# Kernel tuning notes

Hardware: AMD Instinct MI355X
Metric: run time of the kernel (lower is better)

## Reference

```python
"""Hybrid parallel-head-group backbone layer for a diffusion / flow-matching generator.

Latent tokens x (BATCH, SEQ, D_MODEL) lie on a flattened grid of width GRID_W
(row = t // GRID_W, col = t % GRID_W). Context tokens ctx (BATCH, CTX_LEN, D_MODEL)
form an un-noised prefix that runs through the same layer weights and is modulated
by the learned constant c_ctx (D_MODEL,) instead of the per-sample condition
c (BATCH, D_MODEL).

Each layer:
  1. macaron half-step SwiGLU FFN (pre-RMSNorm, adaLN shift/scale/gate, residual 1/2)
  2. token mixing: pre-RMSNorm + adaLN, ONE combined input projection whose columns
     are split into two head groups:
       A) multi-scale centred pooling mixer (PoolFormer style): 4 channel groups with
          window 2/4/8/16 (w x w box on the latent grid, w on the context sequence),
          pool(u) - u, per-group linear map, per-channel scale
       B) bidirectional S5 diagonal complex state-space mixer: 32 groups of 16 channels,
          each group driving a 64-dim complex state (MIMO), ZOH discretisation,
          associative scans per direction; latent scans start from the final context
          state of the same direction; output Re(C h_fwd) + Re(C h_bwd) + D u, GELU, GLU
     outputs concatenated -> ONE output projection -> adaLN-gated residual
  3. macaron half-step SwiGLU FFN
Final RMSNorm. Returns the latent stream (BATCH, SEQ, D_MODEL).
"""
import math
import jax, jax.numpy as jnp
from jax import lax
import numpy as np

D_MODEL = 1024
BATCH = 2
SEQ = 8192
DEPTH = 1

GRID_W = 64
CTX_LEN = 256
MIX_WIDTH = D_MODEL
POOL_WIDTH = MIX_WIDTH // 2
S5_WIDTH = MIX_WIDTH - POOL_WIDTH
POOL_WINDOWS = (2, 4, 8, 16)
N_POOL_GROUPS = len(POOL_WINDOWS)
POOL_CH = POOL_WIDTH // N_POOL_GROUPS
S5_GROUP = 16
S5_GROUPS = S5_WIDTH // S5_GROUP
S5_STATE = 64
D_FF = 2816
N_MOD = 9
EPS = 1e-6
DT_MIN = 1e-3
DT_MAX = 1e-1


def rmsnorm(x, g):
    xf = x.astype(jnp.float32)
    y = xf * lax.rsqrt(jnp.mean(xf * xf, axis=-1, keepdims=True) + EPS)
    return (y * g.astype(jnp.float32)).astype(x.dtype)


def modulate(h, shift, scale):
    return h * (1 + scale) + shift


def swiglu(h, w1, w3, w2):
    return (jax.nn.silu(h @ w1) * (h @ w3)) @ w2


def ffn_sublayer(x, g, shift, scale, gate, w1, w3, w2):
    h = modulate(rmsnorm(x, g), shift, scale)
    return x + 0.5 * gate * swiglu(h, w1, w3, w2)


def window_mean(v, w, axis):
    """Centred mean over w positions along `axis` (count excludes padding), cumulative-sum form."""
    n = v.shape[axis]
    lo = w // 2
    hi = w - 1 - lo
    t = np.arange(n)
    i_hi = np.clip(t + hi + 1, 0, n)
    i_lo = np.clip(t - lo, 0, n)
    vf = jnp.moveaxis(v.astype(jnp.float32), axis, 0)
    s = jnp.concatenate([jnp.zeros_like(vf[:1]), jnp.cumsum(vf, axis=0)], axis=0)
    cnt = (i_hi - i_lo).astype(np.float32).reshape((n,) + (1,) * (vf.ndim - 1))
    m = (s[i_hi] - s[i_lo]) / cnt
    return jnp.moveaxis(m, 0, axis).astype(v.dtype)


def pool_mixer(u, w_pool, scale, rows):
    """u: (B, L, POOL_WIDTH). rows=None -> plain 1D sequence (context); else latent grid (rows, GRID_W)."""
    bn, length, _ = u.shape
    ug = u.reshape(bn, length, N_POOL_GROUPS, POOL_CH)
    outs = []
    for k, w in enumerate(POOL_WINDOWS):
        v = ug[:, :, k]
        if rows is None:
            p = window_mean(v, w, 1)
        else:
            v2 = v.reshape(bn, rows, GRID_W, POOL_CH)
            p = window_mean(window_mean(v2, w, 1), w, 2).reshape(bn, length, POOL_CH)
        outs.append(p - v)
    d = jnp.stack(outs, axis=2)
    y = jnp.einsum('blkc,kcd->blkd', d, w_pool).reshape(bn, length, POOL_WIDTH)
    return y * scale


def s5_discretise(a_re, a_im, log_dt, b):
    """ZOH: Abar = exp(L dt), Bbar = (Abar - 1) / L * B. Returns (G,P), (G,P,16) complex."""
    lam = lax.complex(a_re.astype(jnp.float32), a_im.astype(jnp.float32))
    dt = jnp.exp(log_dt.astype(jnp.float32))[:, None]
    abar = jnp.exp(lam * dt)
    bbar = ((abar - 1) / lam)[..., None] * b
    return abar, bbar


def _ssm_combine(e1, e2):
    a1, b1 = e1
    a2, b2 = e2
    return a2 * a1, a2 * b1 + b2


def s5_scan(abar, bbar, u, h0, reverse):
    """u: (B, L, G, 16) real; h0: (B, G, P) complex or None. Returns states (B, L, G, P)."""
    bu = jnp.einsum('gpc,blgc->blgp', bbar, u.astype(jnp.float32).astype(jnp.complex64))
    if h0 is not None:
        edge = -1 if reverse else 0
        bu = bu.at[:, edge].add(abar * h0)
    a = jnp.broadcast_to(abar, bu.shape)
    _, h = lax.associative_scan(_ssm_combine, (a, bu), axis=1, reverse=reverse)
    return h


def s5_readout(h_f, h_b, u, c_f, c_b, d_skip, w_glu):
    bn, length = u.shape[:2]
    y = (jnp.einsum('gcp,blgp->blgc', c_f, h_f).real
         + jnp.einsum('gcp,blgp->blgc', c_b, h_b).real)
    y = y.reshape(bn, length, S5_WIDTH) + d_skip.astype(jnp.float32) * u.reshape(bn, length, S5_WIDTH).astype(jnp.float32)
    y = jax.nn.gelu(y)
    y = y * jax.nn.sigmoid(y @ w_glu.astype(jnp.float32))
    return y.astype(u.dtype)


def setup_inputs(seed: int = 0) -> dict:
    key = jax.random.key(seed)
    ks = jax.random.split(key, 24)
    f32 = jnp.float32
    D, F, G, P = D_MODEL, D_FF, S5_GROUPS, S5_STATE
    nrm = lambda k, shape, s: jax.random.normal(k, shape, f32) * s
    n_idx = jnp.arange(P, dtype=f32)
    log_dt = jax.random.uniform(ks[14], (DEPTH, 2, G), f32, math.log(DT_MIN), math.log(DT_MAX))
    return {
        "x": nrm(ks[0], (BATCH, SEQ, D), 1.0),
        "c": nrm(ks[1], (BATCH, D), 1.0),
        "ctx": nrm(ks[2], (BATCH, CTX_LEN, D), 1.0),
        "c_ctx": nrm(ks[3], (D,), 1.0),
        "norm_g": 1.0 + nrm(ks[4], (DEPTH, 3, D), 0.02),
        "w_ada": nrm(ks[5], (DEPTH, D, N_MOD * D), 0.5 * D ** -0.5),
        "b_ada": nrm(ks[6], (DEPTH, N_MOD * D), 0.01),
        "ffn_w1": nrm(ks[7], (DEPTH, 2, D, F), D ** -0.5),
        "ffn_w3": nrm(ks[8], (DEPTH, 2, D, F), D ** -0.5),
        "ffn_w2": nrm(ks[9], (DEPTH, 2, F, D), F ** -0.5),
        "w_in": nrm(ks[10], (DEPTH, D, MIX_WIDTH), D ** -0.5),
        "pool_w": nrm(ks[11], (DEPTH, N_POOL_GROUPS, POOL_CH, POOL_CH), POOL_CH ** -0.5),
        "pool_scale": 1.0 + nrm(ks[12], (DEPTH, POOL_WIDTH), 0.02),
        "s5_a_re": -0.5 + nrm(ks[13], (DEPTH, 2, G, P), 0.01),
        "s5_a_im": math.pi * n_idx + nrm(ks[15], (DEPTH, 2, G, P), 0.01),
        "s5_log_dt": log_dt,
        "s5_b_re": nrm(ks[16], (DEPTH, G, P, S5_GROUP), (2.0 * S5_GROUP) ** -0.5),
        "s5_b_im": nrm(ks[17], (DEPTH, G, P, S5_GROUP), (2.0 * S5_GROUP) ** -0.5),
        "s5_c_re": nrm(ks[18], (DEPTH, 2, G, S5_GROUP, P), (2.0 * P) ** -0.5),
        "s5_c_im": nrm(ks[19], (DEPTH, 2, G, S5_GROUP, P), (2.0 * P) ** -0.5),
        "s5_d": nrm(ks[20], (DEPTH, S5_WIDTH), 1.0),
        "s5_w_glu": nrm(ks[21], (DEPTH, S5_WIDTH, S5_WIDTH), S5_WIDTH ** -0.5),
        "w_out": nrm(ks[22], (DEPTH, MIX_WIDTH, D), MIX_WIDTH ** -0.5),
        "final_g": 1.0 + nrm(ks[23], (D,), 0.02),
    }


def reference(x, c, ctx, c_ctx, norm_g, w_ada, b_ada, ffn_w1, ffn_w3, ffn_w2, w_in,
              pool_w, pool_scale, s5_a_re, s5_a_im, s5_log_dt, s5_b_re, s5_b_im,
              s5_c_re, s5_c_im, s5_d, s5_w_glu, w_out, final_g):
    f32 = jnp.float32
    bn, length, _ = x.shape
    rows = length // GRID_W
    lc = ctx.shape[1]
    xl, xc = x, ctx
    for l in range(DEPTH):
        last = l == DEPTH - 1
        ml = jnp.split((jax.nn.silu(c) @ w_ada[l] + b_ada[l])[:, None, :], N_MOD, axis=-1)
        mc = jnp.split((jax.nn.silu(c_ctx) @ w_ada[l] + b_ada[l])[None, None, :], N_MOD, axis=-1)

        xl = ffn_sublayer(xl, norm_g[l, 0], ml[0], ml[1], ml[2], ffn_w1[l, 0], ffn_w3[l, 0], ffn_w2[l, 0])
        xc = ffn_sublayer(xc, norm_g[l, 0], mc[0], mc[1], mc[2], ffn_w1[l, 0], ffn_w3[l, 0], ffn_w2[l, 0])

        hl = modulate(rmsnorm(xl, norm_g[l, 1]), ml[3], ml[4]) @ w_in[l]
        hc = modulate(rmsnorm(xc, norm_g[l, 1]), mc[3], mc[4]) @ w_in[l]
        pool_in_l, s5_in_l = hl[..., :POOL_WIDTH], hl[..., POOL_WIDTH:]
        pool_in_c, s5_in_c = hc[..., :POOL_WIDTH], hc[..., POOL_WIDTH:]

        b_cplx = lax.complex(s5_b_re[l].astype(f32), s5_b_im[l].astype(f32))
        abar_f, bbar_f = s5_discretise(s5_a_re[l, 0], s5_a_im[l, 0], s5_log_dt[l, 0], b_cplx)
        abar_b, bbar_b = s5_discretise(s5_a_re[l, 1], s5_a_im[l, 1], s5_log_dt[l, 1], b_cplx)
        c_f = lax.complex(s5_c_re[l, 0].astype(f32), s5_c_im[l, 0].astype(f32))
        c_b = lax.complex(s5_c_re[l, 1].astype(f32), s5_c_im[l, 1].astype(f32))

        uc = s5_in_c.reshape(bn, lc, S5_GROUPS, S5_GROUP)
        ul = s5_in_l.reshape(bn, length, S5_GROUPS, S5_GROUP)
        hc_f = s5_scan(abar_f, bbar_f, uc, None, False)
        hc_b = s5_scan(abar_b, bbar_b, uc, None, True)
        hl_f = s5_scan(abar_f, bbar_f, ul, hc_f[:, -1], False)
        hl_b = s5_scan(abar_b, bbar_b, ul, hc_b[:, 0], True)

        mix_l = jnp.concatenate([
            pool_mixer(pool_in_l, pool_w[l], pool_scale[l], rows),
            s5_readout(hl_f, hl_b, ul, c_f, c_b, s5_d[l], s5_w_glu[l]),
        ], axis=-1) @ w_out[l]
        xl = xl + ml[5] * mix_l
        if not last:
            mix_c = jnp.concatenate([
                pool_mixer(pool_in_c, pool_w[l], pool_scale[l], None),
                s5_readout(hc_f, hc_b, uc, c_f, c_b, s5_d[l], s5_w_glu[l]),
            ], axis=-1) @ w_out[l]
            xc = xc + mc[5] * mix_c

        xl = ffn_sublayer(xl, norm_g[l, 2], ml[6], ml[7], ml[8], ffn_w1[l, 1], ffn_w3[l, 1], ffn_w2[l, 1])
        if not last:
            xc = ffn_sublayer(xc, norm_g[l, 2], mc[6], mc[7], mc[8], ffn_w1[l, 1], ffn_w3[l, 1], ffn_w2[l, 1])
    return rmsnorm(xl, final_g)
```

## Files before the change

kernel.hip:

```cpp
#include <hip/hip_runtime.h>
#include <hip/hip_cooperative_groups.h>
#include <cstdio>
#include <cstdint>
namespace cg = cooperative_groups;

#define LAS __attribute__((address_space(3)))
typedef unsigned short bf16_t;
typedef short bf16x8 __attribute__((ext_vector_type(8)));
typedef float f32x4 __attribute__((ext_vector_type(4)));
typedef float f32x2 __attribute__((ext_vector_type(2)));
typedef unsigned u32x4 __attribute__((ext_vector_type(4)));
typedef unsigned u32x2 __attribute__((ext_vector_type(2)));

__device__ __forceinline__ unsigned cvt_pk_bf16(float lo, float hi) { unsigned r; asm volatile("v_cvt_pk_bf16_f32 %0, %1, %2" : "=v"(r) : "v"(lo), "v"(hi)); return r; }
__device__ __forceinline__ float bf_lo(unsigned w) { return __builtin_bit_cast(float, w << 16); }
__device__ __forceinline__ float bf_hi(unsigned w) { return __builtin_bit_cast(float, w & 0xffff0000u); }
__device__ __forceinline__ float bf2f(bf16_t h) { return __builtin_bit_cast(float, ((unsigned)h) << 16); }
__device__ __forceinline__ float sigmoid_fast(float x) { return __builtin_amdgcn_rcpf(1.f + __expf(-x)); }
__device__ __forceinline__ float silu_fast(float x) { return x * sigmoid_fast(x); }
__device__ __forceinline__ float gelu_tanh(float x) { const float z = 1.5957691216057308f * (x + 0.044715f * x * x * x); return x * sigmoid_fast(z); }

namespace pg8 {
constexpr int BM = 256, BK = 64, HALF = 128, HTB = HALF * BK * 2, STAGE_BYTES = 8 * HTB, NXCD = 8, WGM = 8;
__host__ __device__ __forceinline__ int lds_byte(int r, int c) { const int st = (r >> 4) * 2 + (c >> 5), rr = r & 15, cc = c & 31, ob = rr * 64 + cc * 2; return st * 1024 + (ob ^ (((ob >> 9) & 1) << 5)); }
__host__ __device__ __forceinline__ void stage_rc(int b, int& R, int& C) { const int st = b / 1024, sb = b % 1024, swz = sb ^ (((sb >> 9) & 1) << 5); R = (st >> 1) * 16 + swz / 64; C = (st & 1) * 32 + (swz % 64) / 2; }
__host__ __device__ __forceinline__ int perm32(int rho) { const int n = rho >> 4, i = rho & 15; return 8 * (i >> 2) + 4 * n + (i & 3); }

struct Unit { int pm, pn, g; };
struct Gemm { const bf16_t* A; const bf16_t* Bt; int lda, ldb, K; size_t gsA, gsB; };

struct StaticOrder {
    int nM, nN, nwg, G, c;
    __device__ void init(int M, int N, int G_, int c_) { nM = M / BM; nN = N / BM; nwg = nM * nN; G = G_; c = c_; }
    __device__ bool next(int i, Unit& u) const {
        const long L = (long)i * G + c; if (L >= nwg) return false;
        int wgid = (int)L; { const int q = nwg / NXCD, r = nwg % NXCD, xcd = wgid % NXCD, off = wgid / NXCD; wgid = (xcd < r ? xcd * (q + 1) : r * (q + 1) + (xcd - r) * q) + off; }
        const int nig = WGM * nN, gid = wgid / nig, fm = gid * WGM, gsz = (nM - fm) < WGM ? (nM - fm) : WGM;
        u.pm = fm + ((wgid % nig) % gsz); u.pn = (wgid % nig) / gsz; u.g = 0; return true;
    }
};
struct GroupOrder {
    int nM, nN, ng, G, c;
    __device__ void init(int nM_, int nN_, int ng_, int G_, int c_) { nM = nM_; nN = nN_; ng = ng_; G = G_; c = c_; }
    __device__ bool next(int i, Unit& u) const {
        if (c >= G) return false;
        const long L = (long)i * G + c; if (L >= (long)ng * nM * nN) return false;
        const int per = nM * nN, l = (int)L; u.g = l / per; const int r = l % per; u.pm = r / nN; u.pn = r % nN; return true;
    }
};

template <class Epi, class Sched>
__device__ __forceinline__ void gemm_phase(LAS unsigned char* lds, const Gemm g, const Sched& S, const Epi& E) {
    int tid_ = threadIdx.x; asm volatile("" : "+v"(tid_));
    const int tid = tid_, wid = __builtin_amdgcn_readfirstlane(tid >> 6), lane = tid & 63, wr = wid >> 2, wc = wid & 3, fr = lane & 15, fq = lane >> 4;
    const int nt = g.K / BK;
    unsigned voffA[2], voffB[2];
#pragma unroll
    for (int i = 0; i < 2; ++i) { int R, C; stage_rc(tid * 16 + i * 8192, R, C); const int Rb = Epi::PERM ? ((R & ~31) + perm32(R & 31)) : R;
        voffA[i] = (unsigned)(R * g.lda + C) * 2u; voffB[i] = (unsigned)(Rb * g.ldb + C) * 2u; }
    const size_t kstep = (size_t)(BK * 2);
    const size_t hstepA = (size_t)HALF * g.lda * 2, hstepB = (size_t)HALF * g.ldb * 2;
    const size_t tstepA = 2 * hstepA, tstepB = 2 * hstepB;
    const unsigned ldsw = (unsigned)wid * 1024u;
    const int aoff = lds_byte(wr * 64 + fr, fq * 8), boff = lds_byte(wc * 32 + fr, fq * 8);
#define PG8_SA(b, h) (((b) * 2 + (h)) * HTB)
#define PG8_SB(b, h) ((4 + (b) * 2 + (h)) * HTB)
#define PG8_STAGE(bufoff, gbase, voff) do { _Pragma("unroll") for (int _i = 0; _i < 2; ++_i) \
        __builtin_amdgcn_global_load_lds((const unsigned*)((const char*)(gbase) + (voff)[_i]), (LAS unsigned*)(lds + (bufoff) + ldsw + _i * 8192), 16, 0, 0); } while (0)
#define PG8_LDA(dst, b, h) do { _Pragma("unroll") for (int m = 0; m < 4; ++m) _Pragma("unroll") for (int k = 0; k < 2; ++k) dst[m][k] = *(const LAS bf16x8*)(lds + PG8_SA(b, h) + aoff + m * 2048 + k * 1024); } while (0)
#define PG8_LDB(dst, b, h) do { _Pragma("unroll") for (int n = 0; n < 2; ++n) _Pragma("unroll") for (int k = 0; k < 2; ++k) dst[n][k] = *(const LAS bf16x8*)(lds + PG8_SB(b, h) + boff + n * 2048 + k * 1024); } while (0)
#define PG8_MMA(ai, bj, At, Bt) do { __builtin_amdgcn_s_setprio(1); _Pragma("unroll") for (int m = 0; m < 4; ++m) _Pragma("unroll") for (int n = 0; n < 2; ++n) _Pragma("unroll") for (int k = 0; k < 2; ++k) \
        acc[ai][bj][m][n] = __builtin_amdgcn_mfma_f32_16x16x32_bf16(Bt[n][k], At[m][k], acc[ai][bj][m][n], 0, 0, 0); __builtin_amdgcn_s_setprio(0); } while (0)
#define PG8_WAIT_V(n) asm volatile("s_waitcnt vmcnt(" #n ")" ::: "memory")
#define PG8_WAIT_L(n) asm volatile("s_waitcnt lgkmcnt(" #n ")" ::: "memory")
#define PG8_BAR __builtin_amdgcn_s_barrier()
#define PG8_SCHED __builtin_amdgcn_sched_barrier(0)
    Unit cur, nxt; int ui = 0;
    if (!S.next(0, cur)) return;
    f32x4 acc[2][2][4][2];
#pragma unroll
    for (int a = 0; a < 2; ++a)
#pragma unroll
        for (int b = 0; b < 2; ++b)
#pragma unroll
            for (int m = 0; m < 4; ++m)
#pragma unroll
                for (int n = 0; n < 2; ++n) acc[a][b][m][n] = (f32x4){0.f, 0.f, 0.f, 0.f};
    bf16x8 At[4][2], B0[2][2], B1[2][2];
    const char* cA = (const char*)(g.A + (size_t)cur.g * g.gsA) + (size_t)cur.pm * tstepA; const char* cB = (const char*)(g.Bt + (size_t)cur.g * g.gsB) + (size_t)cur.pn * tstepB;
    PG8_STAGE(PG8_SB(0, 0), cB, voffB); PG8_STAGE(PG8_SB(0, 1), cB + hstepB, voffB); PG8_STAGE(PG8_SA(0, 0), cA, voffA); PG8_STAGE(PG8_SA(0, 1), cA + hstepA, voffA);
    if (wr == 1) PG8_BAR;
    PG8_WAIT_V(2); PG8_BAR;
    PG8_STAGE(PG8_SB(1, 0), cB + kstep, voffB); PG8_STAGE(PG8_SA(1, 0), cA + kstep, voffA); PG8_STAGE(PG8_SB(1, 1), cB + hstepB + kstep, voffB);
    PG8_WAIT_V(6); PG8_BAR;
    for (;;) {
        const bool has_next = S.next(ui + 1, nxt);
        const char* nA = has_next ? (const char*)(g.A + (size_t)nxt.g * g.gsA) + (size_t)nxt.pm * tstepA : cA;
        const char* nB = has_next ? (const char*)(g.Bt + (size_t)nxt.g * g.gsB) + (size_t)nxt.pn * tstepB : cB;
        for (int t = 0; t < nt; t += 2) {
            const bool last = (t == nt - 2);
            const char* a1 = cA + (size_t)(t + 1) * kstep;
            const char* a2 = last ? nA : cA + (size_t)(t + 2) * kstep; const char* b2 = last ? nB : cB + (size_t)(t + 2) * kstep;
            const char* a3 = a2 + kstep; const char* b3 = b2 + kstep;
            PG8_LDB(B0, 0, 0); PG8_LDB(B1, 0, 1); PG8_SCHED; PG8_LDA(At, 0, 0); PG8_STAGE(PG8_SA(1, 1), a1 + hstepA, voffA);
            PG8_WAIT_V(8); PG8_WAIT_L(0); PG8_BAR; PG8_MMA(0, 0, At, B0); PG8_MMA(0, 1, At, B1); PG8_BAR; PG8_SCHED;
            PG8_LDA(At, 0, 1); PG8_STAGE(PG8_SB(0, 0), b2, voffB); PG8_STAGE(PG8_SB(0, 1), b2 + hstepB, voffB); PG8_STAGE(PG8_SA(0, 0), a2, voffA);
            PG8_WAIT_V(8); PG8_WAIT_L(0); PG8_BAR; PG8_MMA(1, 0, At, B0); PG8_MMA(1, 1, At, B1); PG8_BAR; PG8_SCHED;
            PG8_LDB(B0, 1, 0); PG8_LDB(B1, 1, 1); PG8_SCHED; PG8_LDA(At, 1, 0); PG8_STAGE(PG8_SA(0, 1), a2 + hstepA, voffA);
            PG8_WAIT_V(8); PG8_WAIT_L(0); PG8_BAR; PG8_MMA(0, 0, At, B0); PG8_MMA(0, 1, At, B1); PG8_BAR; PG8_SCHED;
            PG8_LDA(At, 1, 1); PG8_STAGE(PG8_SB(1, 0), b3, voffB); PG8_STAGE(PG8_SB(1, 1), b3 + hstepB, voffB); PG8_STAGE(PG8_SA(1, 0), a3, voffA);
            PG8_WAIT_V(8); PG8_WAIT_L(0); PG8_BAR; PG8_MMA(1, 0, At, B0); PG8_MMA(1, 1, At, B1); PG8_BAR; PG8_SCHED;
        }
        if (wr == 0) PG8_BAR;
        E(acc, cur, wr, wc, fr, fq);
        if (!has_next) break;
#pragma unroll
        for (int a = 0; a < 2; ++a)
#pragma unroll
            for (int b = 0; b < 2; ++b)
#pragma unroll
                for (int m = 0; m < 4; ++m)
#pragma unroll
                    for (int n = 0; n < 2; ++n) acc[a][b][m][n] = (f32x4){0.f, 0.f, 0.f, 0.f};
        cur = nxt; cA = nA; cB = nB; ++ui;
        if (wr == 1) PG8_BAR;
    }
    PG8_WAIT_V(0);
    PG8_BAR;
#undef PG8_SA
#undef PG8_SB
#undef PG8_STAGE
#undef PG8_LDA
#undef PG8_LDB
#undef PG8_MMA
#undef PG8_WAIT_V
#undef PG8_WAIT_L
#undef PG8_BAR
#undef PG8_SCHED
}
}

constexpr int D = 1024, SEQ = 8192, ML = 16384, CTXL = 256, MC = 512, MALL = ML + MC, FF = 2816, NMODW = 9 * 1024;
constexpr int TCH = 32, KS5 = 768, ROWS5 = 512;
constexpr float EPS = 1e-6f;
constexpr size_t MiB = 1u << 20;
constexpr size_t WS_MOD = 128 * 1024, WS_HCTX = 512 * 1024;
constexpr size_t WS_WIN = 1 * MiB, WS_WMIX = 3 * MiB, WS_WGLU = 5 * MiB, WS_BB = 5 * MiB + 512 * 1024, WS_KTAB = 6 * MiB, WS_PW = 8 * MiB;
constexpr size_t WS_W13A = 10 * MiB, WS_W2A = 21 * MiB, WS_W13B = 27 * MiB, WS_W2B = 38 * MiB, WS_WST = 44 * MiB, WS_BS5 = 52 * MiB;
constexpr size_t WS_HN = 76 * MiB, WS_MIX = 109 * MiB, WS_X1C = 141 * MiB, WS_UCTX = 143 * MiB, WS_UB = 144 * MiB;
constexpr size_t WS_POOL = 144 * MiB, WS_AS5 = 160 * MiB, WS_S = 184 * MiB, WS_Y = 200 * MiB, WS_END = 236 * MiB;
constexpr int LDS_BYTES = 147456;

struct KArgs { const float* in[24]; float* out; unsigned char* ws; };

struct EpiUp {
    static constexpr bool PERM = true;
    bf16_t* O;
    __device__ __forceinline__ void operator()(const f32x4 (&acc)[2][2][4][2], const pg8::Unit& u, int wr, int wc, int fr, int fq) const {
        const int row0 = u.pm * 256 + wr * 64 + fr, f0 = u.pn * 128 + wc * 16 + 4 * fq;
#pragma unroll
        for (int ai = 0; ai < 2; ++ai)
#pragma unroll
            for (int m = 0; m < 4; ++m) { bf16_t* rowp = O + (size_t)(row0 + ai * 128 + m * 16) * FF + f0;
#pragma unroll
                for (int bj = 0; bj < 2; ++bj) { const f32x4 a = acc[ai][bj][m][0], b = acc[ai][bj][m][1];
                    u32x2 w; w.x = cvt_pk_bf16(silu_fast(a[0]) * b[0], silu_fast(a[1]) * b[1]); w.y = cvt_pk_bf16(silu_fast(a[2]) * b[2], silu_fast(a[3]) * b[3]);
                    *(u32x2*)(rowp + bj * 64) = w; } }
    }
};
struct EpiRes {
    static constexpr bool PERM = false;
    const float* resid_l; const float* resid_c; float* out_l; float* out_c; const float* gate; float coef;
    __device__ __forceinline__ void operator()(const f32x4 (&acc)[2][2][4][2], const pg8::Unit& u, int wr, int wc, int fr, int fq) const {
        const int set = u.pm < 32 ? 0 : (u.pm < 64 ? 1 : 2);
        const bool isc = u.pm >= 64;
        const float* rb = isc ? resid_c - (size_t)ML * D : resid_l; float* ob = isc ? out_c - (size_t)ML * D : out_l;
        const int row0 = u.pm * 256 + wr * 64 + fr, col0 = u.pn * 256 + wc * 32 + 4 * fq;
        f32x4 gv[2][2];
#pragma unroll
        for (int bj = 0; bj < 2; ++bj)
#pragma unroll
            for (int n = 0; n < 2; ++n) gv[bj][n] = *(const f32x4*)(gate + set * NMODW + col0 + bj * 128 + n * 16) * coef;
#pragma unroll
        for (int ai = 0; ai < 2; ++ai)
#pragma unroll
            for (int m = 0; m < 4; ++m) { const size_t off = (size_t)(row0 + ai * 128 + m * 16) * D + col0;
#pragma unroll
                for (int bj = 0; bj < 2; ++bj)
#pragma unroll
                    for (int n = 0; n < 2; ++n) { const f32x4 r = *(const f32x4*)(rb + off + bj * 128 + n * 16); *(f32x4*)(ob + off + bj * 128 + n * 16) = r + gv[bj][n] * acc[ai][bj][m][n]; }
                asm volatile("" ::: "memory"); }
    }
};
struct EpiWin {
    static constexpr bool PERM = true;
    bf16_t* pool; bf16_t* As5; float* Uctx;
    __device__ __forceinline__ void operator()(const f32x4 (&acc)[2][2][4][2], const pg8::Unit& u, int wr, int wc, int fr, int fq) const {
        const int row0 = u.pm * 256 + wr * 64 + fr;
        const bool isc = u.pm >= 64, ispool = u.pn < 2;
        if (isc && ispool) return;
#pragma unroll
        for (int ai = 0; ai < 2; ++ai)
#pragma unroll
            for (int m = 0; m < 4; ++m) { const int row = row0 + ai * 128 + m * 16;
#pragma unroll
                for (int bj = 0; bj < 2; ++bj) { const int col0 = u.pn * 256 + bj * 128 + wc * 32 + 8 * fq; const f32x4 v0 = acc[ai][bj][m][0], v1 = acc[ai][bj][m][1];
                    if (isc) { float* p = Uctx + (size_t)(row - ML) * 512 + (col0 - 512); *(f32x4*)p = v0; *(f32x4*)(p + 4) = v1; }
                    else { u32x4 w; w.x = cvt_pk_bf16(v0[0], v0[1]); w.y = cvt_pk_bf16(v0[2], v0[3]); w.z = cvt_pk_bf16(v1[0], v1[1]); w.w = cvt_pk_bf16(v1[2], v1[3]);
                        const int b = row >> 13, tok = row & 8191;
                        if (ispool) { const int k = col0 >> 7, slab = (col0 >> 3) & 15; *(u32x4*)(pool + ((size_t)((b * 4 + k) * 16 + slab) * 8192 + tok) * 8) = w; }
                        else { const int cs = col0 - 512, gg = cs >> 4, c0 = cs & 15; *(u32x4*)(As5 + ((size_t)gg * ROWS5 + b * 256 + (tok >> 5)) * KS5 + (tok & 31) * 16 + c0) = w; } } } }
    }
};
struct EpiState {
    static constexpr bool PERM = false;
    float* S;
    __device__ __forceinline__ void operator()(const f32x4 (&acc)[2][2][4][2], const pg8::Unit& u, int wr, int wc, int fr, int fq) const {
        const int row0 = u.pm * 256 + wr * 64 + fr, col0 = wc * 32 + 4 * fq;
#pragma unroll
        for (int ai = 0; ai < 2; ++ai)
#pragma unroll
            for (int m = 0; m < 4; ++m) { float* rowp = S + ((size_t)u.g * ROWS5 + row0 + ai * 128 + m * 16) * 256 + col0;
#pragma unroll
                for (int bj = 0; bj < 2; ++bj)
#pragma unroll
                    for (int n = 0; n < 2; ++n) *(f32x4*)(rowp + bj * 128 + n * 16) = acc[ai][bj][m][n]; }
    }
};
struct EpiS5 {
    static constexpr bool PERM = true;
    bf16_t* Y;
    __device__ __forceinline__ void operator()(const f32x4 (&acc)[2][2][4][2], const pg8::Unit& u, int wr, int wc, int fr, int fq) const {
        const int row0 = u.pm * 256 + wr * 64 + fr;
#pragma unroll
        for (int ai = 0; ai < 2; ++ai)
#pragma unroll
            for (int m = 0; m < 4; ++m) { const int row = row0 + ai * 128 + m * 16, b = row >> 8, chunk = row & 255;
#pragma unroll
                for (int bj = 0; bj < 2; ++bj) { const int n0 = u.pn * 256 + bj * 128 + wc * 32 + 8 * fq, t = n0 >> 4, c0 = n0 & 15; const f32x4 v0 = acc[ai][bj][m][0], v1 = acc[ai][bj][m][1];
                    u32x4 w; w.x = cvt_pk_bf16(gelu_tanh(v0[0]), gelu_tanh(v0[1])); w.y = cvt_pk_bf16(gelu_tanh(v0[2]), gelu_tanh(v0[3]));
                    w.z = cvt_pk_bf16(gelu_tanh(v1[0]), gelu_tanh(v1[1])); w.w = cvt_pk_bf16(gelu_tanh(v1[2]), gelu_tanh(v1[3]));
                    *(u32x4*)(Y + (size_t)(b * SEQ + chunk * TCH + t) * 512 + u.g * 16 + c0) = w; } }
    }
};
struct EpiGlu {
    static constexpr bool PERM = true;
    const bf16_t* Y; bf16_t* mix;
    __device__ __forceinline__ void operator()(const f32x4 (&acc)[2][2][4][2], const pg8::Unit& u, int wr, int wc, int fr, int fq) const {
        const int row0 = u.pm * 256 + wr * 64 + fr;
#pragma unroll
        for (int ai = 0; ai < 2; ++ai)
#pragma unroll
            for (int m = 0; m < 4; ++m) { const int row = row0 + ai * 128 + m * 16;
#pragma unroll
                for (int bj = 0; bj < 2; ++bj) { const int col0 = u.pn * 256 + bj * 128 + wc * 32 + 8 * fq; const f32x4 v0 = acc[ai][bj][m][0], v1 = acc[ai][bj][m][1];
                    const u32x4 y = *(const u32x4*)(Y + (size_t)row * 512 + col0); u32x4 w;
                    w.x = cvt_pk_bf16(bf_lo(y.x) * sigmoid_fast(v0[0]), bf_hi(y.x) * sigmoid_fast(v0[1])); w.y = cvt_pk_bf16(bf_lo(y.y) * sigmoid_fast(v0[2]), bf_hi(y.y) * sigmoid_fast(v0[3]));
                    w.z = cvt_pk_bf16(bf_lo(y.z) * sigmoid_fast(v1[0]), bf_hi(y.z) * sigmoid_fast(v1[1])); w.w = cvt_pk_bf16(bf_lo(y.w) * sigmoid_fast(v1[2]), bf_hi(y.w) * sigmoid_fast(v1[3]));
                    *(u32x4*)(mix + (size_t)row * D + 512 + col0) = w; } }
    }
};

__device__ __forceinline__ float wave_sum(float v) {
#pragma unroll
    for (int o = 1; o < 64; o <<= 1) v += __shfl_xor(v, o);
    return v;
}
__device__ __forceinline__ void transpose_item(const float* W, int ldw, bf16_t* WT, int ldd, int mode, LAS float* scr, int kb, int nb, int lane) {
    const int k0 = 64 * kb, n0 = 32 * nb;
#pragma unroll 8
    for (int i = 0; i < 32; ++i) { const int kk = 2 * i + (lane >> 5); scr[kk * 33 + (lane & 31)] = W[(size_t)(k0 + kk) * ldw + n0 + (lane & 31)]; }
    asm volatile("s_waitcnt lgkmcnt(0)" ::: "memory");
    const int c = lane & 7;
#pragma unroll
    for (int j = 0; j < 4; ++j) { const int n = (lane >> 3) + 8 * j, ncol = n0 + n; const LAS float* s = scr + (8 * c) * 33 + n;
        const int row = mode == 0 ? ncol : (8 * (ncol >> 2) + (ncol & 3) + (mode == 2 ? 4 : 0));
        u32x4 o; o.x = cvt_pk_bf16(s[0 * 33], s[1 * 33]); o.y = cvt_pk_bf16(s[2 * 33], s[3 * 33]); o.z = cvt_pk_bf16(s[4 * 33], s[5 * 33]); o.w = cvt_pk_bf16(s[6 * 33], s[7 * 33]);
        *(u32x4*)(WT + (size_t)row * ldd + k0 + 8 * c) = o; }
    asm volatile("s_waitcnt lgkmcnt(0)" ::: "memory");
}
__device__ __forceinline__ void norm_mod_row(const float* xrow, const float* g, const float* shift, const float* scale, bf16_t* orow, int lane) {
    const f32x4* xr = (const f32x4*)xrow + lane; f32x4 v[4]; float s = 0.f;
#pragma unroll
    for (int j = 0; j < 4; ++j) { v[j] = xr[64 * j]; s += (v[j].x * v[j].x + v[j].y * v[j].y) + (v[j].z * v[j].z + v[j].w * v[j].w); }
    const float r = 1.0f / sqrtf(wave_sum(s) * (1.f / D) + EPS);
    u32x2* o8 = (u32x2*)orow + lane;
#pragma unroll
    for (int j = 0; j < 4; ++j) { const f32x4 gg = ((const f32x4*)g)[lane + 64 * j], sh = ((const f32x4*)shift)[lane + 64 * j], sc = ((const f32x4*)scale)[lane + 64 * j];
        const f32x4 y = (v[j] * r) * gg; const f32x4 h = y * (sc + 1.0f) + sh; u32x2 w; w.x = cvt_pk_bf16(h.x, h.y); w.y = cvt_pk_bf16(h.z, h.w); o8[64 * j] = w; }
}


#define XB_TMO      128
#define XB_XCNT(j)  (256  + 64 * (j))
#define XB_XSUB(j)  (1280 + 64 * (j))
#define XB_XGEN(j)  (2304 + 64 * (j))
#define XB_TOP      3328
#define XB_TOPGEN   3392
#define XCD_BAR_WORDS 3456
#define XB_SPIN_CAP (1u << 22)
__device__ __forceinline__ unsigned xb_ld(unsigned* p)              { return __hip_atomic_load(p, __ATOMIC_RELAXED, __HIP_MEMORY_SCOPE_AGENT); }
__device__ __forceinline__ unsigned xb_add(unsigned* p, unsigned v) { return __hip_atomic_fetch_add(p, v, __ATOMIC_RELAXED, __HIP_MEMORY_SCOPE_AGENT); }
__device__ __forceinline__ unsigned xb_xcc_id() { return (unsigned)__builtin_amdgcn_s_getreg((3 << 11) | 20) & 0xFu; }
#define XB_SPIN(cond, bar) do { unsigned _sp = 0; while (cond) { __builtin_amdgcn_s_sleep(1); \
    if ((++_sp & 255u) == 0u) { if (xb_ld(&(bar)[XB_TMO])) break; if (_sp > XB_SPIN_CAP) { atomicAdd(&(bar)[XB_TMO], 1u); break; } } } } while (0)
struct XcdBarrier { unsigned* bar; unsigned x; volatile LAS unsigned* st; };
__device__ __forceinline__ XcdBarrier xcd_barrier_post(unsigned* bar, volatile LAS unsigned* st) {
    XcdBarrier b; b.bar = bar; b.x = xb_xcc_id(); b.st = st;
    if (threadIdx.x == 0) (void)xb_add(&bar[XB_XCNT(b.x)], 1u);
    return b;
}
__device__ __forceinline__ void xcd_barrier_complete(unsigned* bar, unsigned x, unsigned& nloc, unsigned& nx) {
    const unsigned G = gridDim.x * gridDim.y * gridDim.z;
    unsigned sum, cnt, mine, sp = 0u;
    for (;;) {
        sum = 0u; cnt = 0u; mine = 0u;
#pragma unroll
        for (unsigned j = 0; j < 16; ++j) { const unsigned c = xb_ld(&bar[XB_XCNT(j)]); sum += c; cnt += (c > 0u) ? 1u : 0u; mine = (j == x) ? c : mine; }
        if (sum == G) break;
        __builtin_amdgcn_s_sleep(1);
        if ((++sp & 255u) == 0u) { if (xb_ld(&bar[XB_TMO])) break; if (sp > XB_SPIN_CAP) { atomicAdd(&bar[XB_TMO], 1u); break; } }
    }
    nloc = mine > 0u ? mine : 1u; nx = cnt > 0u ? cnt : 1u;
}
__device__ __forceinline__ void xcd_barrier(const XcdBarrier& b) {
    asm volatile("s_waitcnt vmcnt(0)" ::: "memory");
    __syncthreads();
    if (threadIdx.x == 0) {
        unsigned* bar = b.bar;
        __builtin_amdgcn_s_waitcnt(0);
        unsigned nloc = b.st[0], nx = b.st[1];
        if (nloc == 0u) { xcd_barrier_complete(bar, b.x, nloc, nx); b.st[0] = nloc; b.st[1] = nx; }
        const unsigned old = xb_add(&bar[XB_XSUB(b.x)], 1u);
        const unsigned gen = old / nloc;
        if (old + 1u == (gen + 1u) * nloc) {
            __builtin_amdgcn_fence(__ATOMIC_RELEASE, "agent");
            asm volatile("s_waitcnt vmcnt(0)" ::: "memory");
            const unsigned og = xb_add(&bar[XB_TOP], 1u);
            const unsigned tg = og / nx;
            if (og + 1u == (tg + 1u) * nx) xb_add(&bar[XB_TOPGEN], 1u);
            else XB_SPIN(xb_ld(&bar[XB_TOPGEN]) == tg, bar);
            __builtin_amdgcn_fence(__ATOMIC_ACQUIRE, "agent");
            xb_add(&bar[XB_XGEN(b.x)], 1u);
            asm volatile("s_waitcnt vmcnt(0)" ::: "memory");
        } else {
            XB_SPIN(xb_ld(&bar[XB_XGEN(b.x)]) == gen, bar);
            __builtin_amdgcn_fence(__ATOMIC_ACQUIRE, "agent");
            asm volatile("s_waitcnt vmcnt(0)" ::: "memory");
        }
    }
    __syncthreads();
}
#ifndef PHMASK
#define PHMASK 0xFFFFF
#endif
#ifndef REPMASK
#define REPMASK 0
#endif
#ifndef XSYNC
#define XSYNC 0
#endif
#define PH(k) for (int rep_ = 0; rep_ < 1 + (((REPMASK) >> (k)) & 1); ++rep_) if constexpr (((PHMASK) >> (k)) & 1)
__global__ void __launch_bounds__(512, 2) fwd_megakernel(KArgs a) {
    extern __shared__ __attribute__((aligned(16))) unsigned char lds_raw[];
    LAS unsigned char* lds = (LAS unsigned char*)lds_raw;
    cg::grid_group grid = cg::this_grid();
    const int tid = threadIdx.x, lane = tid & 63, wave = __builtin_amdgcn_readfirstlane(tid >> 6);
    const int G = gridDim.x, bid = blockIdx.x;
    const int gw = bid * 8 + wave, NGW = G * 8;
    volatile LAS unsigned* bst = (volatile LAS unsigned*)(lds + LDS_BYTES - 64);
    if (tid == 0) { bst[0] = 0u; bst[1] = 0u; }
    __syncthreads();
    const XcdBarrier xbar = xcd_barrier_post((unsigned*)a.ws, bst);
#define GSYNC() xcd_barrier(xbar)
#define ws (a.ws)
#define xin_ (a.in[0])
#define cvec (a.in[1])
#define ctx (a.in[2])
#define cctx (a.in[3])
#define norm_g (a.in[4])
#define w_ada (a.in[5])
#define b_ada (a.in[6])
#define mod ((float*)(ws + WS_MOD))
#define Hctx ((f32x2*)(ws + WS_HCTX))
#define Win_t ((bf16_t*)(ws + WS_WIN))
#define Wmix_t ((bf16_t*)(ws + WS_WMIX))
#define Wglu_t ((bf16_t*)(ws + WS_WGLU))
#define BB ((f32x2*)(ws + WS_BB))
#define Ktab ((float*)(ws + WS_KTAB))
#define PW ((f32x2*)(ws + WS_PW))
#define W13a ((bf16_t*)(ws + WS_W13A))
#define W2a ((bf16_t*)(ws + WS_W2A))
#define W13b ((bf16_t*)(ws + WS_W13B))
#define W2b ((bf16_t*)(ws + WS_W2B))
#define Wst ((bf16_t*)(ws + WS_WST))
#define Bs5 ((bf16_t*)(ws + WS_BS5))
#define Hn ((bf16_t*)(ws + WS_HN))
#define mixcat ((bf16_t*)(ws + WS_MIX))
#define X1c ((float*)(ws + WS_X1C))
#define Uctx ((float*)(ws + WS_UCTX))
#define Ubuf ((bf16_t*)(ws + WS_UB))
#define poolb ((bf16_t*)(ws + WS_POOL))
#define As5 ((bf16_t*)(ws + WS_AS5))
#define Sbuf ((float*)(ws + WS_S))
#define Ybuf ((bf16_t*)(ws + WS_Y))
#define out (a.out)

    PH(0) {
        LAS float* sc = (LAS float*)lds;
        LAS float* red = (LAS float*)(lds + 16384);
        for (int i = tid; i < 3072; i += 512) { const float v = i < 2048 ? cvec[i] : cctx[i - 2048]; sc[i] = v / (1.f + expf(-v)); }
        __syncthreads();
        for (int strip = bid; strip < 288; strip += G) {
            const int cg4 = tid & 7, kk = tid >> 3;
            f32x4 a0 = {0.f, 0.f, 0.f, 0.f}, a1 = a0, a2 = a0;
#pragma unroll 4
            for (int it = 0; it < 16; ++it) { const int k = kk + 64 * it; const f32x4 w = *(const f32x4*)(w_ada + (size_t)k * NMODW + strip * 32 + cg4 * 4);
                a0 += w * sc[k]; a1 += w * sc[1024 + k]; a2 += w * sc[2048 + k]; }
#pragma unroll
            for (int i = 0; i < 4; ++i) { red[kk * 100 + cg4 * 4 + i] = a0[i]; red[kk * 100 + 32 + cg4 * 4 + i] = a1[i]; red[kk * 100 + 64 + cg4 * 4 + i] = a2[i]; }
            __syncthreads();
            if (tid < 96) { float s = 0.f;
#pragma unroll 8
                for (int k2 = 0; k2 < 64; ++k2) s += red[k2 * 100 + tid]; const int r = tid >> 5, col = strip * 32 + (tid & 31); mod[r * NMODW + col] = s + b_ada[col]; }
            __syncthreads();
        }
        LAS f32x2* pwL = (LAS f32x2*)(lds + 65536);
        LAS f32x2* bbL = (LAS f32x2*)(lds + 65536 + 17408);
        LAS f32x2* cL = (LAS f32x2*)(lds + 65536 + 17408 + 8192);
        const float* a_re = a.in[13]; const float* a_im = a.in[14]; const float* log_dt = a.in[15]; const float* b_re = a.in[16]; const float* b_im = a.in[17];
        const float* c_re = a.in[18]; const float* c_im = a.in[19];
#pragma unroll 1
        for (int it = G - 1 - bid; it < 64; it += G) {
            const int g = it >> 1, dir = it & 1, pd = dir * 32 + g;
            const float dt = expf(log_dt[pd]);
            for (int idx = tid; idx < 33 * 64; idx += 512) { const int tau = idx >> 6, p = idx & 63; const float are = a_re[pd * 64 + p], aim = a_im[pd * 64 + p];
                const float mag = expf(are * dt * (float)tau); double ang = (double)aim * (double)dt * (double)tau; ang -= 6.283185307179586 * rint(ang * 0.15915494309189535);
                float sn, cs; sincosf((float)ang, &sn, &cs); const f32x2 v = {mag * cs, mag * sn}; pwL[idx] = v; PW[(size_t)it * 33 * 64 + idx] = v; }
            for (int idx = tid; idx < 1024; idx += 512) { const f32x2 v = {c_re[(size_t)pd * 1024 + idx], c_im[(size_t)pd * 1024 + idx]}; cL[idx] = v; }
            __syncthreads();
            for (int idx = tid; idx < 1024; idx += 512) { const int p = idx >> 4; const float are = a_re[pd * 64 + p], aim = a_im[pd * 64 + p]; const float zr = are * dt, zi = aim * dt;
                float qr, qi;
                if (zr * zr + zi * zi < 0.25f) { float tr = 1.f, ti = 0.f;
                    for (int k = 12; k >= 2; --k) { const float ik = 1.0f / (float)k, wr_ = zr * ik, wi_ = zi * ik; const float nr = 1.f + (wr_ * tr - wi_ * ti), ni = wr_ * ti + wi_ * tr; tr = nr; ti = ni; }
                    qr = dt * tr; qi = dt * ti; }
                else { const f32x2 ab = pwL[64 + p]; const float nr = ab.x - 1.f, ni = ab.y, den = are * are + aim * aim; qr = (nr * are + ni * aim) / den; qi = (ni * are - nr * aim) / den; }
                const float br = b_re[(size_t)g * 1024 + idx], bi = b_im[(size_t)g * 1024 + idx];
                const f32x2 v = {qr * br - qi * bi, qr * bi + qi * br}; bbL[idx] = v; BB[(size_t)it * 1024 + idx] = v; }
            __syncthreads();
#pragma unroll 1
            for (int j = 0; j < 16; ++j) { const int idx = tid + 512 * j, tau = idx >> 8, c = (idx >> 4) & 15, cc = idx & 15; float s = 0.f;
#pragma unroll 8
                for (int p = 0; p < 64; ++p) { const f32x2 C = cL[c * 64 + p], w = pwL[tau * 64 + p], b = bbL[p * 16 + cc]; const float zr = C.x * w.x - C.y * w.y, zi = C.x * w.y + C.y * w.x; s += zr * b.x - zi * b.y; }
                Ktab[(size_t)it * 8192 + idx] = s; }
            __syncthreads();
        }
    }
    grid.sync();

    PH(1) {
        LAS float* scr = (LAS float*)(lds + wave * 16384);
        constexpr int I_UP = 16 * 88, I_DN = 44 * 32, I_IN = 16 * 32, I_OUT = 8 * 32, I_GLU = 8 * 16;
        constexpr int NITEMS = 4 * I_UP + 2 * I_DN + I_IN + I_OUT + I_GLU;
        for (int it = gw; it < NITEMS; it += NGW) {
            int r = it;
            if (r < I_UP) { transpose_item(a.in[7], FF, W13a, D, 1, scr, r / 88, r % 88, lane); continue; } r -= I_UP;
            if (r < I_UP) { transpose_item(a.in[8], FF, W13a, D, 2, scr, r / 88, r % 88, lane); continue; } r -= I_UP;
            if (r < I_DN) { transpose_item(a.in[9], D, W2a, FF, 0, scr, r / 32, r % 32, lane); continue; } r -= I_DN;
            if (r < I_UP) { transpose_item(a.in[7] + (size_t)D * FF, FF, W13b, D, 1, scr, r / 88, r % 88, lane); continue; } r -= I_UP;
            if (r < I_UP) { transpose_item(a.in[8] + (size_t)D * FF, FF, W13b, D, 2, scr, r / 88, r % 88, lane); continue; } r -= I_UP;
            if (r < I_DN) { transpose_item(a.in[9] + (size_t)D * FF, D, W2b, FF, 0, scr, r / 32, r % 32, lane); continue; } r -= I_DN;
            if (r < I_IN) { transpose_item(a.in[10], D, Win_t, D, 0, scr, r / 32, r % 32, lane); continue; } r -= I_IN;
            if (r < I_OUT) { transpose_item(a.in[22] + (size_t)512 * D, D, Wmix_t + 512, D, 0, scr, r / 32, r % 32, lane); continue; } r -= I_OUT;
            transpose_item(a.in[21], 512, Wglu_t, 512, 0, scr, r / 16, r % 16, lane);
        }
        {
            const float* pool_w = a.in[11]; const float* pool_scale = a.in[12]; const float* w_out = a.in[22];
            for (int it = G - 1 - bid; it < 64; it += G) { const int k = it >> 4, cb = it & 15;
                f32x2 ac[8];
#pragma unroll
                for (int i = 0; i < 8; ++i) ac[i] = (f32x2){0.f, 0.f};
                for (int d = 0; d < 128; ++d) { const f32x2 wo = *(const f32x2*)(w_out + (size_t)(k * 128 + d) * D + 2 * tid) * pool_scale[k * 128 + d];
#pragma unroll
                    for (int i = 0; i < 8; ++i) ac[i] += wo * pool_w[(size_t)(k * 128 + cb * 8 + i) * 128 + d]; }
                u32x4 w0, w1; w0.x = cvt_pk_bf16(ac[0].x, ac[1].x); w0.y = cvt_pk_bf16(ac[2].x, ac[3].x); w0.z = cvt_pk_bf16(ac[4].x, ac[5].x); w0.w = cvt_pk_bf16(ac[6].x, ac[7].x);
                w1.x = cvt_pk_bf16(ac[0].y, ac[1].y); w1.y = cvt_pk_bf16(ac[2].y, ac[3].y); w1.z = cvt_pk_bf16(ac[4].y, ac[5].y); w1.w = cvt_pk_bf16(ac[6].y, ac[7].y);
                *(u32x4*)(Wmix_t + (size_t)(2 * tid) * D + k * 128 + cb * 8) = w0; *(u32x4*)(Wmix_t + (size_t)(2 * tid + 1) * D + k * 128 + cb * 8) = w1; }
        }
        {
            const float* c_re = a.in[18]; const float* c_im = a.in[19]; const float* dskip = a.in[20];
            const int gt = bid * 512 + tid, NT = G * 512;
            for (int e = gt; e < 32 * 512 * 96; e += NT) { const int k8 = e % 96, n = (e / 96) & 511, g = e / (96 * 512), t = n >> 4, c = n & 15; float v[8];
                if (k8 < 64) { const int s = k8 >> 1, c0 = (k8 & 1) * 8;
#pragma unroll
                    for (int i = 0; i < 8; ++i) v[i] = 0.f;
                    if (s <= t) { const float* kp = Ktab + ((size_t)((g * 2 + 0) * 32 + (t - s)) * 256 + c * 16 + c0); const f32x4 k0 = *(const f32x4*)kp, k1 = *(const f32x4*)(kp + 4);
                        v[0] += k0.x; v[1] += k0.y; v[2] += k0.z; v[3] += k0.w; v[4] += k1.x; v[5] += k1.y; v[6] += k1.z; v[7] += k1.w; }
                    if (s >= t) { const float* kp = Ktab + ((size_t)((g * 2 + 1) * 32 + (s - t)) * 256 + c * 16 + c0); const f32x4 k0 = *(const f32x4*)kp, k1 = *(const f32x4*)(kp + 4);
                        v[0] += k0.x; v[1] += k0.y; v[2] += k0.z; v[3] += k0.w; v[4] += k1.x; v[5] += k1.y; v[6] += k1.z; v[7] += k1.w; }
                    if (s == t) { const float dv = dskip[g * 16 + c];
#pragma unroll
                        for (int i = 0; i < 8; ++i) if (c0 + i == c) v[i] += dv; }
                } else { const int j = k8 - 64, part = j >> 3, p0 = (j & 7) * 8, dir = part >> 1, ex = dir == 0 ? t + 1 : 32 - t;
#pragma unroll
                    for (int i = 0; i < 8; ++i) { const int p = p0 + i; const size_t ci = ((size_t)(dir * 32 + g) * 16 + c) * 64 + p; const float cr = c_re[ci], cim = c_im[ci]; const f32x2 w = PW[((size_t)(g * 2 + dir) * 33 + ex) * 64 + p];
                        const float zr = cr * w.x - cim * w.y, zi = cr * w.y + cim * w.x; v[i] = (part & 1) ? -zi : zr; } }
                u32x4 o; o.x = cvt_pk_bf16(v[0], v[1]); o.y = cvt_pk_bf16(v[2], v[3]); o.z = cvt_pk_bf16(v[4], v[5]); o.w = cvt_pk_bf16(v[6], v[7]);
                *(u32x4*)(Bs5 + ((size_t)g * 512 + n) * KS5 + k8 * 8) = o; }
            for (int e = gt; e < 32 * 256 * 64; e += NT) { const int k8 = e & 63, n = (e >> 6) & 255, g = e >> 14, dir = n >> 7, reim = (n >> 6) & 1, p = n & 63, s = k8 >> 1, c0 = (k8 & 1) * 8, ex = dir == 0 ? 31 - s : s;
                const f32x2 w = PW[((size_t)(g * 2 + dir) * 33 + ex) * 64 + p]; float v[8];
#pragma unroll
                for (int i = 0; i < 8; ++i) { const f32x2 b = BB[((size_t)(g * 2 + dir) * 64 + p) * 16 + c0 + i]; v[i] = reim ? (w.x * b.y + w.y * b.x) : (w.x * b.x - w.y * b.y); }
                u32x4 o; o.x = cvt_pk_bf16(v[0], v[1]); o.y = cvt_pk_bf16(v[2], v[3]); o.z = cvt_pk_bf16(v[4], v[5]); o.w = cvt_pk_bf16(v[6], v[7]);
                *(u32x4*)(Wst + ((size_t)g * 256 + n) * 512 + k8 * 8) = o; }
        }
        for (int m = gw; m < MALL; m += NGW) { const int set = m < SEQ ? 0 : (m < ML ? 1 : 2); const float* src = m < ML ? xin_ + (size_t)m * D : ctx + (size_t)(m - ML) * D;
            norm_mod_row(src, norm_g, mod + set * NMODW + 0 * 1024, mod + set * NMODW + 1 * 1024, Hn + (size_t)m * D, lane); }
    }
    GSYNC();

    PH(2) { pg8::Gemm g{Hn, W13a, D, D, D, 0, 0}; pg8::StaticOrder S; S.init(MALL, 2 * FF, G, bid); EpiUp E{Ubuf}; pg8::gemm_phase(lds, g, S, E); }
    GSYNC();
    PH(3) { pg8::Gemm g{Ubuf, W2a, FF, FF, FF, 0, 0}; pg8::StaticOrder S; S.init(MALL, D, G, bid); EpiRes E{xin_, ctx, out, X1c, mod + 2 * 1024, 0.5f}; pg8::gemm_phase(lds, g, S, E); }
    GSYNC();
    PH(4) for (int m = gw; m < MALL; m += NGW) { const int set = m < SEQ ? 0 : (m < ML ? 1 : 2); const float* src = m < ML ? out + (size_t)m * D : X1c + (size_t)(m - ML) * D;
        norm_mod_row(src, norm_g + 1024, mod + set * NMODW + 3 * 1024, mod + set * NMODW + 4 * 1024, Hn + (size_t)m * D, lane); }
    GSYNC();
    PH(5) { pg8::Gemm g{Hn, Win_t, D, D, D, 0, 0}; pg8::StaticOrder S; S.init(MALL, D, G, bid); EpiWin E{poolb, As5, Uctx}; pg8::gemm_phase(lds, g, S, E); }
    GSYNC();
    PH(6) {
        const int Gg = G < 64 ? G : 64;
        { pg8::Gemm g{As5, Wst, KS5, 512, 512, (size_t)ROWS5 * KS5, (size_t)256 * 512}; pg8::GroupOrder S; S.init(2, 1, 32, Gg, bid); EpiState E{Sbuf}; pg8::gemm_phase(lds, g, S, E); }
        const int r1 = (bid + G - Gg % G) % G;
        for (int it = r1; it < 16; it += G) { const int wi = it * 8 + wave, b = wi >> 6, g = (wi >> 1) & 31, dir = wi & 1;
            const f32x2 av = PW[((size_t)(g * 2 + dir) * 33 + 1) * 64 + lane]; f32x2 bb[16];
#pragma unroll
            for (int i = 0; i < 16; ++i) bb[i] = BB[((size_t)(g * 2 + dir) * 64 + lane) * 16 + i];
            float hr = 0.f, hi = 0.f;
#pragma unroll 4
            for (int step = 0; step < CTXL; ++step) { const int t = dir == 0 ? step : CTXL - 1 - step; const f32x4* up = (const f32x4*)(Uctx + (size_t)(b * CTXL + t) * 512 + g * 16);
                const f32x4 u0 = up[0], u1 = up[1], u2 = up[2], u3 = up[3]; float sr = 0.f, si = 0.f;
#pragma unroll
                for (int i = 0; i < 4; ++i) { sr += bb[i].x * u0[i]; si += bb[i].y * u0[i]; }
#pragma unroll
                for (int i = 0; i < 4; ++i) { sr += bb[4 + i].x * u1[i]; si += bb[4 + i].y * u1[i]; }
#pragma unroll
                for (int i = 0; i < 4; ++i) { sr += bb[8 + i].x * u2[i]; si += bb[8 + i].y * u2[i]; }
#pragma unroll
                for (int i = 0; i < 4; ++i) { sr += bb[12 + i].x * u3[i]; si += bb[12 + i].y * u3[i]; }
                const float nr = av.x * hr - av.y * hi + sr, ni = av.x * hi + av.y * hr + si; hr = nr; hi = ni; }
            Hctx[(size_t)wi * 64 + lane] = (f32x2){hr, hi}; }
        const int r2 = (bid + 2 * G - (Gg + 16) % G) % G;
        LAS bf16_t* raw = (LAS bf16_t*)lds;
        LAS float* rowb = (LAS float*)(lds + 131072);
        for (int it = r2; it < 128; it += G) { const int b = it >> 6, k = (it >> 4) & 3, slab = it & 15;
            __syncthreads();
            const bf16_t* src = poolb + (size_t)it * 8192 * 8;
#pragma unroll 4
            for (int i = 0; i < 16; ++i) { const int tok = i * 512 + tid; *(LAS u32x4*)(raw + tok * 8) = *(const u32x4*)(src + (size_t)tok * 8); }
            __syncthreads();
            const int c = tid >> 3, ch = tid & 7, w = 2 << k, lo = w >> 1, hi = w - 1 - lo;
            const int clo = c - lo < 0 ? 0 : c - lo, chi = c + hi > 63 ? 63 : c + hi; const float icc = 1.0f / (float)(chi - clo + 1);
            float vs = 0.f;
            for (int r = 0; r <= hi; ++r) vs += bf2f(raw[(r * 64 + c) * 8 + ch]);
            for (int r = 0; r < 128; ++r) {
                const int rlo = r - lo < 0 ? 0 : r - lo, rhi = r + hi > 127 ? 127 : r + hi;
                LAS float* rb = rowb + (r & 1) * 512;
                rb[c * 8 + ch] = vs / (float)(rhi - rlo + 1);
                __syncthreads();
                float hs = 0.f;
                for (int c2 = clo; c2 <= chi; ++c2) hs += rb[c2 * 8 + ch];
                const float dval = hs * icc - bf2f(raw[(r * 64 + c) * 8 + ch]);
                const float d1 = __shfl_down(dval, 1); unsigned p01 = cvt_pk_bf16(dval, d1);
                const unsigned p23 = __shfl_down(p01, 2); const unsigned q0 = __shfl_down(p01, 4), q1 = __shfl_down(p23, 4);
                if (ch == 0) { u32x4 o; o.x = p01; o.y = p23; o.z = q0; o.w = q1; *(u32x4*)(mixcat + (size_t)(b * SEQ + r * 64 + c) * D + k * 128 + slab * 8) = o; }
                if (r + 1 + hi <= 127) vs += bf2f(raw[((r + 1 + hi) * 64 + c) * 8 + ch]);
                if (r - lo >= 0) vs -= bf2f(raw[((r - lo) * 64 + c) * 8 + ch]);
            }
        }
    }
    GSYNC();
    PH(7) for (int it = bid; it < 16; it += G) { const int wi = it * 8 + wave, b = wi >> 6, g = (wi >> 1) & 31, dir = wi & 1;
        const f32x2 a32 = PW[((size_t)(g * 2 + dir) * 33 + 32) * 64 + lane]; f32x2 h = Hctx[(size_t)wi * 64 + lane];
        const size_t rbase = (size_t)g * ROWS5 + b * 256;
        for (int s0 = 0; s0 < 256; s0 += 16) { float sre[16], sim[16];
#pragma unroll
            for (int i = 0; i < 16; ++i) { const int j = dir == 0 ? s0 + i : 255 - s0 - i; const float* sp = Sbuf + (rbase + j) * 256 + dir * 128 + lane; sre[i] = sp[0]; sim[i] = sp[64]; }
#pragma unroll
            for (int i = 0; i < 16; ++i) { const int j = dir == 0 ? s0 + i : 255 - s0 - i; bf16_t* hp = As5 + (rbase + j) * KS5 + 512 + dir * 128 + lane;
                hp[0] = (bf16_t)(cvt_pk_bf16(h.x, 0.f) & 0xffffu); hp[64] = (bf16_t)(cvt_pk_bf16(h.y, 0.f) & 0xffffu);
                const float nr = a32.x * h.x - a32.y * h.y + sre[i], ni = a32.x * h.y + a32.y * h.x + sim[i]; h.x = nr; h.y = ni; } }
    }
    GSYNC();
    PH(8) { pg8::Gemm g{As5, Bs5, KS5, KS5, KS5, (size_t)ROWS5 * KS5, (size_t)512 * KS5}; pg8::GroupOrder S; S.init(2, 2, 32, G, bid); EpiS5 E{Ybuf}; pg8::gemm_phase(lds, g, S, E); }
    GSYNC();
    PH(9) { pg8::Gemm g{Ybuf, Wglu_t, 512, 512, 512, 0, 0}; pg8::StaticOrder S; S.init(ML, 512, G, bid); EpiGlu E{Ybuf, mixcat}; pg8::gemm_phase(lds, g, S, E); }
    GSYNC();
    PH(10) { pg8::Gemm g{mixcat, Wmix_t, D, D, D, 0, 0}; pg8::StaticOrder S; S.init(ML, D, G, bid); EpiRes E{out, out, out, out, mod + 5 * 1024, 1.0f}; pg8::gemm_phase(lds, g, S, E); }
    GSYNC();
    PH(11) for (int m = gw; m < ML; m += NGW) { const int set = m < SEQ ? 0 : 1;
        norm_mod_row(out + (size_t)m * D, norm_g + 2048, mod + set * NMODW + 6 * 1024, mod + set * NMODW + 7 * 1024, Hn + (size_t)m * D, lane); }
    GSYNC();
    PH(12) { pg8::Gemm g{Hn, W13b, D, D, D, 0, 0}; pg8::StaticOrder S; S.init(ML, 2 * FF, G, bid); EpiUp E{Ubuf}; pg8::gemm_phase(lds, g, S, E); }
    GSYNC();
    PH(13) { pg8::Gemm g{Ubuf, W2b, FF, FF, FF, 0, 0}; pg8::StaticOrder S; S.init(ML, D, G, bid); EpiRes E{out, out, out, out, mod + 8 * 1024, 0.5f}; pg8::gemm_phase(lds, g, S, E); }
    GSYNC();
    for (int xs_ = 0; xs_ < XSYNC; ++xs_) GSYNC();
    PH(14) {
        const float* fg = a.in[23];
        for (int m = gw; m < ML; m += NGW) { f32x4* xr = (f32x4*)(out + (size_t)m * D) + lane; f32x4 v[4]; float s = 0.f;
#pragma unroll
            for (int j = 0; j < 4; ++j) { v[j] = xr[64 * j]; s += (v[j].x * v[j].x + v[j].y * v[j].y) + (v[j].z * v[j].z + v[j].w * v[j].w); }
            const float r = 1.0f / sqrtf(wave_sum(s) * (1.f / D) + EPS);
#pragma unroll
            for (int j = 0; j < 4; ++j) xr[64 * j] = (v[j] * r) * ((const f32x4*)fg)[lane + 64 * j]; }
    }
}

#undef ws
#undef xin_
#undef cvec
#undef ctx
#undef cctx
#undef norm_g
#undef w_ada
#undef b_ada
#undef mod
#undef Hctx
#undef Win_t
#undef Wmix_t
#undef Wglu_t
#undef BB
#undef Ktab
#undef PW
#undef W13a
#undef W2a
#undef W13b
#undef W2b
#undef Wst
#undef Bs5
#undef Hn
#undef mixcat
#undef X1c
#undef Uctx
#undef Ubuf
#undef poolb
#undef As5
#undef Sbuf
#undef Ybuf
#undef out
extern "C" void kernel_launch(void* const* d_in, const int* in_sizes, int n_in, void* d_out, int out_size, void* d_ws, size_t ws_size, hipStream_t stream) {
    static int grid = 0;
    if (grid == 0) {
        if (n_in != 24 || out_size != ML * D || ws_size < WS_END) { fprintf(stderr, "kernel_launch: unexpected shapes (n_in %d out %d ws %zu)\n", n_in, out_size, ws_size); grid = -1; return; }
        int dev = 0, cus = 0, per_cu = 0;
        hipGetDevice(&dev); hipDeviceGetAttribute(&cus, hipDeviceAttributeMultiprocessorCount, dev);
        hipFuncSetAttribute((const void*)fwd_megakernel, hipFuncAttributeMaxDynamicSharedMemorySize, LDS_BYTES);
        if (hipOccupancyMaxActiveBlocksPerMultiprocessor(&per_cu, (const void*)fwd_megakernel, 512, LDS_BYTES) != hipSuccess || per_cu < 1) per_cu = 1;
        (void)hipGetLastError();
        grid = cus * 1;
        if (grid <= 0) grid = 256;
    }
    if (grid < 0) return;
    if (hipMemsetAsync(d_ws, 0, 16384, stream) != hipSuccess) { fprintf(stderr, "kernel_launch: memset failed\n"); return; }
    KArgs a{};
    for (int i = 0; i < 24; ++i) a.in[i] = (const float*)d_in[i];
    a.out = (float*)d_out; a.ws = (unsigned char*)d_ws;
    void* args[] = {&a};
    hipError_t e = hipLaunchCooperativeKernel((const void*)fwd_megakernel, dim3(grid), dim3(512), args, LDS_BYTES, stream);
    if (e != hipSuccess) fprintf(stderr, "cooperative launch failed: %s (grid %d)\n", hipGetErrorString(e), grid);
}
```

Before: 1.199 ms.

## Split-K the context-row GEMM tiles and spread kernel-table build across more blocks

Adds a TailOrder scheduler that splits the context rows (pm>=64) of the FFN-down and input-projection GEMMs into split-K mini-tiles. Their partial sums go to workspace and are reduced in the following norm phase or the S5 context scan. This targets tail imbalance when a few ctx tiles with a long K serialize at the end of a phase. The S5 Ktab precompute is spread over four times as many work items, and the workspace memset is replaced with an in-kernel zeroing before the first grid sync. The cost is extra partial-sum memory traffic and reduction work.

```diff
diff --git a/kernel.hip b/kernel.hip
--- a/kernel.hip
+++ b/kernel.hip
@@ -26,26 +26,35 @@
 __host__ __device__ __forceinline__ void stage_rc(int b, int& R, int& C) { const int st = b / 1024, sb = b % 1024, swz = sb ^ (((sb >> 9) & 1) << 5); R = (st >> 1) * 16 + swz / 64; C = (st & 1) * 32 + (swz % 64) / 2; }
 __host__ __device__ __forceinline__ int perm32(int rho) { const int n = rho >> 4, i = rho & 15; return 8 * (i >> 2) + 4 * n + (i & 3); }
 
-struct Unit { int pm, pn, g; };
+struct Unit { int pm, pn, g, k0, nt; };
 struct Gemm { const bf16_t* A; const bf16_t* Bt; int lda, ldb, K; size_t gsA, gsB; };
 
 struct StaticOrder {
-    int nM, nN, nwg, G, c;
-    __device__ void init(int M, int N, int G_, int c_) { nM = M / BM; nN = N / BM; nwg = nM * nN; G = G_; c = c_; }
+    int nM, nN, nwg, G, c, ntf;
+    __device__ void init(int M, int N, int K, int G_, int c_) { nM = M / BM; nN = N / BM; nwg = nM * nN; G = G_; c = c_; ntf = K / BK; }
+    __device__ bool next(int i, Unit& u) const { const long L = (long)i * G + c; if (L >= nwg) return false; unit_of((int)L, u); return true; }
+    __device__ void unit_of(int L, Unit& u) const {
+        int wgid = L; { const int q = nwg / NXCD, r = nwg % NXCD, xcd = wgid % NXCD, off = wgid / NXCD; wgid = (xcd < r ? xcd * (q + 1) : r * (q + 1) + (xcd - r) * q) + off; }
+        const int nig = WGM * nN, gid = wgid / nig, fm = gid * WGM, gsz = (nM - fm) < WGM ? (nM - fm) : WGM;
+        u.pm = fm + ((wgid % nig) % gsz); u.pn = (wgid % nig) / gsz; u.g = 0; u.k0 = 0; u.nt = ntf;
+    }
+};
+struct TailOrder {
+    StaticOrder base; int nmini, nks, pn0, npn;
+    __device__ void init(int M, int N, int K, int G_, int c_, int nmini_, int nks_, int pn0_, int npn_) { base.init(M, N, K, G_, c_); nmini = nmini_; nks = nks_; pn0 = pn0_; npn = npn_; }
     __device__ bool next(int i, Unit& u) const {
-        const long L = (long)i * G + c; if (L >= nwg) return false;
-        int wgid = (int)L; { const int q = nwg / NXCD, r = nwg % NXCD, xcd = wgid % NXCD, off = wgid / NXCD; wgid = (xcd < r ? xcd * (q + 1) : r * (q + 1) + (xcd - r) * q) + off; }
-        const int nig = WGM * nN, gid = wgid / nig, fm = gid * WGM, gsz = (nM - fm) < WGM ? (nM - fm) : WGM;
-        u.pm = fm + ((wgid % nig) % gsz); u.pn = (wgid % nig) / gsz; u.g = 0; return true;
+        const long L = (long)i * base.G + base.c; if (L < base.nwg) { base.unit_of((int)L, u); return true; }
+        const int idx = (int)(L - base.nwg); if (idx >= nmini) return false;
+        const int ks = idx % nks, t = idx / nks; u.pm = 64 + t / npn; u.pn = pn0 + t % npn; u.g = 0; u.k0 = ks * 256; u.nt = 4; return true;
     }
 };
 struct GroupOrder {
-    int nM, nN, ng, G, c;
-    __device__ void init(int nM_, int nN_, int ng_, int G_, int c_) { nM = nM_; nN = nN_; ng = ng_; G = G_; c = c_; }
+    int nM, nN, ng, G, c, ntf;
+    __device__ void init(int nM_, int nN_, int ng_, int K, int G_, int c_) { nM = nM_; nN = nN_; ng = ng_; G = G_; c = c_; ntf = K / BK; }
     __device__ bool next(int i, Unit& u) const {
         if (c >= G) return false;
         const long L = (long)i * G + c; if (L >= (long)ng * nM * nN) return false;
-        const int per = nM * nN, l = (int)L; u.g = l / per; const int r = l % per; u.pm = r / nN; u.pn = r % nN; return true;
+        const int per = nM * nN, l = (int)L; u.g = l / per; const int r = l % per; u.pm = r / nN; u.pn = r % nN; u.k0 = 0; u.nt = ntf; return true;
     }
 };
 
@@ -53,7 +62,6 @@
 __device__ __forceinline__ void gemm_phase(LAS unsigned char* lds, const Gemm g, const Sched& S, const Epi& E) {
     int tid_ = threadIdx.x; asm volatile("" : "+v"(tid_));
     const int tid = tid_, wid = __builtin_amdgcn_readfirstlane(tid >> 6), lane = tid & 63, wr = wid >> 2, wc = wid & 3, fr = lane & 15, fq = lane >> 4;
-    const int nt = g.K / BK;
     unsigned voffA[2], voffB[2];
 #pragma unroll
     for (int i = 0; i < 2; ++i) { int R, C; stage_rc(tid * 16 + i * 8192, R, C); const int Rb = Epi::PERM ? ((R & ~31) + perm32(R & 31)) : R;
@@ -87,7 +95,7 @@
 #pragma unroll
                 for (int n = 0; n < 2; ++n) acc[a][b][m][n] = (f32x4){0.f, 0.f, 0.f, 0.f};
     bf16x8 At[4][2], B0[2][2], B1[2][2];
-    const char* cA = (const char*)(g.A + (size_t)cur.g * g.gsA) + (size_t)cur.pm * tstepA; const char* cB = (const char*)(g.Bt + (size_t)cur.g * g.gsB) + (size_t)cur.pn * tstepB;
+    const char* cA = (const char*)(g.A + (size_t)cur.g * g.gsA + cur.k0) + (size_t)cur.pm * tstepA; const char* cB = (const char*)(g.Bt + (size_t)cur.g * g.gsB + cur.k0) + (size_t)cur.pn * tstepB;
     PG8_STAGE(PG8_SB(0, 0), cB, voffB); PG8_STAGE(PG8_SB(0, 1), cB + hstepB, voffB); PG8_STAGE(PG8_SA(0, 0), cA, voffA); PG8_STAGE(PG8_SA(0, 1), cA + hstepA, voffA);
     if (wr == 1) PG8_BAR;
     PG8_WAIT_V(2); PG8_BAR;
@@ -95,8 +103,9 @@
     PG8_WAIT_V(6); PG8_BAR;
     for (;;) {
         const bool has_next = S.next(ui + 1, nxt);
-        const char* nA = has_next ? (const char*)(g.A + (size_t)nxt.g * g.gsA) + (size_t)nxt.pm * tstepA : cA;
-        const char* nB = has_next ? (const char*)(g.Bt + (size_t)nxt.g * g.gsB) + (size_t)nxt.pn * tstepB : cB;
+        const char* nA = has_next ? (const char*)(g.A + (size_t)nxt.g * g.gsA + nxt.k0) + (size_t)nxt.pm * tstepA : cA;
+        const char* nB = has_next ? (const char*)(g.Bt + (size_t)nxt.g * g.gsB + nxt.k0) + (size_t)nxt.pn * tstepB : cB;
+        const int nt = cur.nt;
         for (int t = 0; t < nt; t += 2) {
             const bool last = (t == nt - 2);
             const char* a1 = cA + (size_t)(t + 1) * kstep;
@@ -148,7 +157,8 @@
 constexpr size_t WS_WIN = 1 * MiB, WS_WMIX = 3 * MiB, WS_WGLU = 5 * MiB, WS_BB = 5 * MiB + 512 * 1024, WS_KTAB = 6 * MiB, WS_PW = 8 * MiB;
 constexpr size_t WS_W13A = 10 * MiB, WS_W2A = 21 * MiB, WS_W13B = 27 * MiB, WS_W2B = 38 * MiB, WS_WST = 44 * MiB, WS_BS5 = 52 * MiB;
 constexpr size_t WS_HN = 76 * MiB, WS_MIX = 109 * MiB, WS_X1C = 141 * MiB, WS_UCTX = 143 * MiB, WS_UB = 144 * MiB;
-constexpr size_t WS_POOL = 144 * MiB, WS_AS5 = 160 * MiB, WS_S = 184 * MiB, WS_Y = 200 * MiB, WS_END = 236 * MiB;
+constexpr size_t WS_POOL = 144 * MiB, WS_AS5 = 160 * MiB, WS_S = 184 * MiB, WS_Y = 200 * MiB, WS_UCTXP = 216 * MiB, WS_END = 236 * MiB;
+constexpr size_t WS_PC = WS_MIX;
 constexpr int LDS_BYTES = 147456;
 
 struct KArgs { const float* in[24]; float* out; unsigned char* ws; };
@@ -170,12 +180,21 @@
 };
 struct EpiRes {
     static constexpr bool PERM = false;
-    const float* resid_l; const float* resid_c; float* out_l; float* out_c; const float* gate; float coef;
+    const float* resid_l; float* out_l; float* part_c; const float* gate; float coef;
     __device__ __forceinline__ void operator()(const f32x4 (&acc)[2][2][4][2], const pg8::Unit& u, int wr, int wc, int fr, int fq) const {
-        const int set = u.pm < 32 ? 0 : (u.pm < 64 ? 1 : 2);
-        const bool isc = u.pm >= 64;
-        const float* rb = isc ? resid_c - (size_t)ML * D : resid_l; float* ob = isc ? out_c - (size_t)ML * D : out_l;
+        const int set = u.pm < 32 ? 0 : 1;
         const int row0 = u.pm * 256 + wr * 64 + fr, col0 = u.pn * 256 + wc * 32 + 4 * fq;
+        if (u.pm >= 64) { float* pb = part_c + (size_t)(u.k0 >> 8) * MC * D;
+#pragma unroll
+            for (int ai = 0; ai < 2; ++ai)
+#pragma unroll
+                for (int m = 0; m < 4; ++m) { const size_t off = (size_t)(row0 - ML + ai * 128 + m * 16) * D + col0;
+#pragma unroll
+                    for (int bj = 0; bj < 2; ++bj)
+#pragma unroll
+                        for (int n = 0; n < 2; ++n) *(f32x4*)(pb + off + bj * 128 + n * 16) = acc[ai][bj][m][n]; }
+            return; }
+        const float* rb = resid_l; float* ob = out_l;
         f32x4 gv[2][2];
 #pragma unroll
         for (int bj = 0; bj < 2; ++bj)
@@ -205,7 +224,7 @@
             for (int m = 0; m < 4; ++m) { const int row = row0 + ai * 128 + m * 16;
 #pragma unroll
                 for (int bj = 0; bj < 2; ++bj) { const int col0 = u.pn * 256 + bj * 128 + wc * 32 + 8 * fq; const f32x4 v0 = acc[ai][bj][m][0], v1 = acc[ai][bj][m][1];
-                    if (isc) { float* p = Uctx + (size_t)(row - ML) * 512 + (col0 - 512); *(f32x4*)p = v0; *(f32x4*)(p + 4) = v1; }
+                    if (isc) { float* p = Uctx + (size_t)(u.k0 >> 8) * MC * 512 + (size_t)(row - ML) * 512 + (col0 - 512); *(f32x4*)p = v0; *(f32x4*)(p + 4) = v1; }
                     else { u32x4 w; w.x = cvt_pk_bf16(v0[0], v0[1]); w.y = cvt_pk_bf16(v0[2], v0[3]); w.z = cvt_pk_bf16(v1[0], v1[1]); w.w = cvt_pk_bf16(v1[2], v1[3]);
                         const int b = row >> 13, tok = row & 8191;
                         if (ispool) { const int k = col0 >> 7, slab = (col0 >> 3) & 15; *(u32x4*)(pool + ((size_t)((b * 4 + k) * 16 + slab) * 8192 + tok) * 8) = w; }
@@ -371,7 +390,7 @@
     volatile LAS unsigned* bst = (volatile LAS unsigned*)(lds + LDS_BYTES - 64);
     if (tid == 0) { bst[0] = 0u; bst[1] = 0u; }
     __syncthreads();
-    const XcdBarrier xbar = xcd_barrier_post((unsigned*)a.ws, bst);
+    if (bid == 0) for (int i = tid; i < XCD_BAR_WORDS; i += 512) ((unsigned*)a.ws)[i] = 0u;
 #define GSYNC() xcd_barrier(xbar)
 #define ws (a.ws)
 #define xin_ (a.in[0])
@@ -398,7 +417,8 @@
 #define Hn ((bf16_t*)(ws + WS_HN))
 #define mixcat ((bf16_t*)(ws + WS_MIX))
 #define X1c ((float*)(ws + WS_X1C))
-#define Uctx ((float*)(ws + WS_UCTX))
+#define Uctx ((float*)(ws + WS_UCTXP))
+#define Pc ((float*)(ws + WS_PC))
 #define Ubuf ((bf16_t*)(ws + WS_UB))
 #define poolb ((bf16_t*)(ws + WS_POOL))
 #define As5 ((bf16_t*)(ws + WS_AS5))
@@ -431,12 +451,13 @@
         const float* a_re = a.in[13]; const float* a_im = a.in[14]; const float* log_dt = a.in[15]; const float* b_re = a.in[16]; const float* b_im = a.in[17];
         const float* c_re = a.in[18]; const float* c_im = a.in[19];
 #pragma unroll 1
-        for (int it = G - 1 - bid; it < 64; it += G) {
+        for (int it2 = G - 1 - bid; it2 < 256; it2 += G) {
+            const int it = it2 >> 2, qq = it2 & 3; const bool wr_tab = qq == 0;
             const int g = it >> 1, dir = it & 1, pd = dir * 32 + g;
             const float dt = expf(log_dt[pd]);
             for (int idx = tid; idx < 33 * 64; idx += 512) { const int tau = idx >> 6, p = idx & 63; const float are = a_re[pd * 64 + p], aim = a_im[pd * 64 + p];
                 const float mag = expf(are * dt * (float)tau); double ang = (double)aim * (double)dt * (double)tau; ang -= 6.283185307179586 * rint(ang * 0.15915494309189535);
-                float sn, cs; sincosf((float)ang, &sn, &cs); const f32x2 v = {mag * cs, mag * sn}; pwL[idx] = v; PW[(size_t)it * 33 * 64 + idx] = v; }
+                float sn, cs; sincosf((float)ang, &sn, &cs); const f32x2 v = {mag * cs, mag * sn}; pwL[idx] = v; if (wr_tab) PW[(size_t)it * 33 * 64 + idx] = v; }
             for (int idx = tid; idx < 1024; idx += 512) { const f32x2 v = {c_re[(size_t)pd * 1024 + idx], c_im[(size_t)pd * 1024 + idx]}; cL[idx] = v; }
             __syncthreads();
             for (int idx = tid; idx < 1024; idx += 512) { const int p = idx >> 4; const float are = a_re[pd * 64 + p], aim = a_im[pd * 64 + p]; const float zr = are * dt, zi = aim * dt;
@@ -446,10 +467,10 @@
                     qr = dt * tr; qi = dt * ti; }
                 else { const f32x2 ab = pwL[64 + p]; const float nr = ab.x - 1.f, ni = ab.y, den = are * are + aim * aim; qr = (nr * are + ni * aim) / den; qi = (ni * are - nr * aim) / den; }
                 const float br = b_re[(size_t)g * 1024 + idx], bi = b_im[(size_t)g * 1024 + idx];
-                const f32x2 v = {qr * br - qi * bi, qr * bi + qi * br}; bbL[idx] = v; BB[(size_t)it * 1024 + idx] = v; }
+                const f32x2 v = {qr * br - qi * bi, qr * bi + qi * br}; bbL[idx] = v; if (wr_tab) BB[(size_t)it * 1024 + idx] = v; }
             __syncthreads();
 #pragma unroll 1
-            for (int j = 0; j < 16; ++j) { const int idx = tid + 512 * j, tau = idx >> 8, c = (idx >> 4) & 15, cc = idx & 15; float s = 0.f;
+            for (int j = 0; j < 4; ++j) { const int idx = qq * 2048 + tid + 512 * j, tau = idx >> 8, c = (idx >> 4) & 15, cc = idx & 15; float s = 0.f;
 #pragma unroll 8
                 for (int p = 0; p < 64; ++p) { const f32x2 C = cL[c * 64 + p], w = pwL[tau * 64 + p], b = bbL[p * 16 + cc]; const float zr = C.x * w.x - C.y * w.y, zi = C.x * w.y + C.y * w.x; s += zr * b.x - zi * b.y; }
                 Ktab[(size_t)it * 8192 + idx] = s; }
@@ -457,6 +478,7 @@
         }
     }
     grid.sync();
+    const XcdBarrier xbar = xcd_barrier_post((unsigned*)ws, bst);
 
     PH(1) {
         LAS float* scr = (LAS float*)(lds + wave * 16384);
@@ -519,26 +541,49 @@
     }
     GSYNC();
 
-    PH(2) { pg8::Gemm g{Hn, W13a, D, D, D, 0, 0}; pg8::StaticOrder S; S.init(MALL, 2 * FF, G, bid); EpiUp E{Ubuf}; pg8::gemm_phase(lds, g, S, E); }
-    GSYNC();
-    PH(3) { pg8::Gemm g{Ubuf, W2a, FF, FF, FF, 0, 0}; pg8::StaticOrder S; S.init(MALL, D, G, bid); EpiRes E{xin_, ctx, out, X1c, mod + 2 * 1024, 0.5f}; pg8::gemm_phase(lds, g, S, E); }
-    GSYNC();
-    PH(4) for (int m = gw; m < MALL; m += NGW) { const int set = m < SEQ ? 0 : (m < ML ? 1 : 2); const float* src = m < ML ? out + (size_t)m * D : X1c + (size_t)(m - ML) * D;
-        norm_mod_row(src, norm_g + 1024, mod + set * NMODW + 3 * 1024, mod + set * NMODW + 4 * 1024, Hn + (size_t)m * D, lane); }
-    GSYNC();
-    PH(5) { pg8::Gemm g{Hn, Win_t, D, D, D, 0, 0}; pg8::StaticOrder S; S.init(MALL, D, G, bid); EpiWin E{poolb, As5, Uctx}; pg8::gemm_phase(lds, g, S, E); }
+    PH(2) { pg8::Gemm g{Hn, W13a, D, D, D, 0, 0}; pg8::StaticOrder S; S.init(MALL, 2 * FF, D, G, bid); EpiUp E{Ubuf}; pg8::gemm_phase(lds, g, S, E); }
+    GSYNC();
+    PH(3) { pg8::Gemm g{Ubuf, W2a, FF, FF, FF, 0, 0}; pg8::TailOrder S; S.init(ML, D, FF, G, bid, 88, 11, 0, 4); EpiRes E{xin_, out, Pc, mod + 2 * 1024, 0.5f}; pg8::gemm_phase(lds, g, S, E); }
+    GSYNC();
+    PH(4) {
+        for (int m = gw; m < ML; m += NGW) { const int set = m < SEQ ? 0 : 1;
+            norm_mod_row(out + (size_t)m * D, norm_g + 1024, mod + set * NMODW + 3 * 1024, mod + set * NMODW + 4 * 1024, Hn + (size_t)m * D, lane); }
+        for (int m = gw; m < MC; m += NGW) {
+            const f32x4* xr = (const f32x4*)(ctx + (size_t)m * D) + lane; f32x4 v[4]; float ss = 0.f;
+#pragma unroll
+            for (int j = 0; j < 4; ++j) { f32x4 p = {0.f, 0.f, 0.f, 0.f};
+#pragma unroll
+                for (int ks = 0; ks < 11; ++ks) p += ((const f32x4*)(Pc + (size_t)ks * MC * D + (size_t)m * D))[lane + 64 * j];
+                v[j] = xr[64 * j] + (((const f32x4*)(mod + 2 * NMODW + 2 * 1024))[lane + 64 * j] * 0.5f) * p;
+                ss += (v[j].x * v[j].x + v[j].y * v[j].y) + (v[j].z * v[j].z + v[j].w * v[j].w); }
+            const float r = 1.0f / sqrtf(wave_sum(ss) * (1.f / D) + EPS);
+            u32x2* o8 = (u32x2*)(Hn + (size_t)(ML + m) * D) + lane;
+#pragma unroll
+            for (int j = 0; j < 4; ++j) { const f32x4 gg = ((const f32x4*)(norm_g + 1024))[lane + 64 * j], sh = ((const f32x4*)(mod + 2 * NMODW + 3 * 1024))[lane + 64 * j], sc = ((const f32x4*)(mod + 2 * NMODW + 4 * 1024))[lane + 64 * j];
+                const f32x4 y = (v[j] * r) * gg; const f32x4 h = y * (sc + 1.0f) + sh; u32x2 w; w.x = cvt_pk_bf16(h.x, h.y); w.y = cvt_pk_bf16(h.z, h.w); o8[64 * j] = w; }
+        }
+    }
+    GSYNC();
+    PH(5) { pg8::Gemm g{Hn, Win_t, D, D, D, 0, 0}; pg8::TailOrder S; S.init(ML, D, D, G, bid, 16, 4, 2, 2); EpiWin E{poolb, As5, Uctx}; pg8::gemm_phase(lds, g, S, E); }
     GSYNC();
     PH(6) {
         const int Gg = G < 64 ? G : 64;
-        { pg8::Gemm g{As5, Wst, KS5, 512, 512, (size_t)ROWS5 * KS5, (size_t)256 * 512}; pg8::GroupOrder S; S.init(2, 1, 32, Gg, bid); EpiState E{Sbuf}; pg8::gemm_phase(lds, g, S, E); }
+        { pg8::Gemm g{As5, Wst, KS5, 512, 512, (size_t)ROWS5 * KS5, (size_t)256 * 512}; pg8::GroupOrder S; S.init(2, 1, 32, 512, Gg, bid); EpiState E{Sbuf}; pg8::gemm_phase(lds, g, S, E); }
         const int r1 = (bid + G - Gg % G) % G;
-        for (int it = r1; it < 16; it += G) { const int wi = it * 8 + wave, b = wi >> 6, g = (wi >> 1) & 31, dir = wi & 1;
+        for (int it = r1; it < 16; it += G) { const int wi = it * 8 + wave, b = wi >> 6, g = (wi >> 1) & 31, dir = wi & 1, g0 = (it & 7) * 4;
+            LAS float* ul = (LAS float*)lds;
+            __syncthreads();
+#pragma unroll 2
+            for (int i = 0; i < 8; ++i) { const int idx = i * 512 + tid, t = idx >> 4, q = idx & 15; const size_t off = (size_t)(b * CTXL + t) * 512 + g0 * 16 + q * 4;
+                const f32x4 s4 = (*(const f32x4*)(Uctx + off) + *(const f32x4*)(Uctx + (size_t)MC * 512 + off)) + (*(const f32x4*)(Uctx + (size_t)2 * MC * 512 + off) + *(const f32x4*)(Uctx + (size_t)3 * MC * 512 + off));
+                *(LAS f32x4*)(ul + t * 64 + q * 4) = s4; }
             const f32x2 av = PW[((size_t)(g * 2 + dir) * 33 + 1) * 64 + lane]; f32x2 bb[16];
 #pragma unroll
             for (int i = 0; i < 16; ++i) bb[i] = BB[((size_t)(g * 2 + dir) * 64 + lane) * 16 + i];
-            float hr = 0.f, hi = 0.f;
+            __syncthreads();
+            float hr = 0.f, hi = 0.f; const int gl = (wave >> 1) * 16;
 #pragma unroll 4
-            for (int step = 0; step < CTXL; ++step) { const int t = dir == 0 ? step : CTXL - 1 - step; const f32x4* up = (const f32x4*)(Uctx + (size_t)(b * CTXL + t) * 512 + g * 16);
+            for (int step = 0; step < CTXL; ++step) { const int t = dir == 0 ? step : CTXL - 1 - step; const LAS f32x4* up = (const LAS f32x4*)(ul + t * 64 + gl);
                 const f32x4 u0 = up[0], u1 = up[1], u2 = up[2], u3 = up[3]; float sr = 0.f, si = 0.f;
 #pragma unroll
                 for (int i = 0; i < 4; ++i) { sr += bb[i].x * u0[i]; si += bb[i].y * u0[i]; }
@@ -592,18 +637,18 @@
                 const float nr = a32.x * h.x - a32.y * h.y + sre[i], ni = a32.x * h.y + a32.y * h.x + sim[i]; h.x = nr; h.y = ni; } }
     }
     GSYNC();
-    PH(8) { pg8::Gemm g{As5, Bs5, KS5, KS5, KS5, (size_t)ROWS5 * KS5, (size_t)512 * KS5}; pg8::GroupOrder S; S.init(2, 2, 32, G, bid); EpiS5 E{Ybuf}; pg8::gemm_phase(lds, g, S, E); }
-    GSYNC();
-    PH(9) { pg8::Gemm g{Ybuf, Wglu_t, 512, 512, 512, 0, 0}; pg8::StaticOrder S; S.init(ML, 512, G, bid); EpiGlu E{Ybuf, mixcat}; pg8::gemm_phase(lds, g, S, E); }
-    GSYNC();
-    PH(10) { pg8::Gemm g{mixcat, Wmix_t, D, D, D, 0, 0}; pg8::StaticOrder S; S.init(ML, D, G, bid); EpiRes E{out, out, out, out, mod + 5 * 1024, 1.0f}; pg8::gemm_phase(lds, g, S, E); }
+    PH(8) { pg8::Gemm g{As5, Bs5, KS5, KS5, KS5, (size_t)ROWS5 * KS5, (size_t)512 * KS5}; pg8::GroupOrder S; S.init(2, 2, 32, KS5, G, bid); EpiS5 E{Ybuf}; pg8::gemm_phase(lds, g, S, E); }
+    GSYNC();
+    PH(9) { pg8::Gemm g{Ybuf, Wglu_t, 512, 512, 512, 0, 0}; pg8::StaticOrder S; S.init(ML, 512, 512, G, bid); EpiGlu E{Ybuf, mixcat}; pg8::gemm_phase(lds, g, S, E); }
+    GSYNC();
+    PH(10) { pg8::Gemm g{mixcat, Wmix_t, D, D, D, 0, 0}; pg8::StaticOrder S; S.init(ML, D, D, G, bid); EpiRes E{out, out, Pc, mod + 5 * 1024, 1.0f}; pg8::gemm_phase(lds, g, S, E); }
     GSYNC();
     PH(11) for (int m = gw; m < ML; m += NGW) { const int set = m < SEQ ? 0 : 1;
         norm_mod_row(out + (size_t)m * D, norm_g + 2048, mod + set * NMODW + 6 * 1024, mod + set * NMODW + 7 * 1024, Hn + (size_t)m * D, lane); }
     GSYNC();
-    PH(12) { pg8::Gemm g{Hn, W13b, D, D, D, 0, 0}; pg8::StaticOrder S; S.init(ML, 2 * FF, G, bid); EpiUp E{Ubuf}; pg8::gemm_phase(lds, g, S, E); }
-    GSYNC();
-    PH(13) { pg8::Gemm g{Ubuf, W2b, FF, FF, FF, 0, 0}; pg8::StaticOrder S; S.init(ML, D, G, bid); EpiRes E{out, out, out, out, mod + 8 * 1024, 0.5f}; pg8::gemm_phase(lds, g, S, E); }
+    PH(12) { pg8::Gemm g{Hn, W13b, D, D, D, 0, 0}; pg8::StaticOrder S; S.init(ML, 2 * FF, D, G, bid); EpiUp E{Ubuf}; pg8::gemm_phase(lds, g, S, E); }
+    GSYNC();
+    PH(13) { pg8::Gemm g{Ubuf, W2b, FF, FF, FF, 0, 0}; pg8::StaticOrder S; S.init(ML, D, FF, G, bid); EpiRes E{out, out, Pc, mod + 8 * 1024, 0.5f}; pg8::gemm_phase(lds, g, S, E); }
     GSYNC();
     for (int xs_ = 0; xs_ < XSYNC; ++xs_) GSYNC();
     PH(14) {
@@ -643,6 +688,7 @@
 #undef mixcat
 #undef X1c
 #undef Uctx
+#undef Pc
 #undef Ubuf
 #undef poolb
 #undef As5
@@ -662,7 +708,6 @@
         if (grid <= 0) grid = 256;
     }
     if (grid < 0) return;
-    if (hipMemsetAsync(d_ws, 0, 16384, stream) != hipSuccess) { fprintf(stderr, "kernel_launch: memset failed\n"); return; }
     KArgs a{};
     for (int i = 0; i < 24; ++i) a.in[i] = (const float*)d_in[i];
     a.out = (float*)d_out; a.ws = (unsigned char*)d_ws;
```

New measurement: 1.119 ms. 6.7% less time.
